# Kernel tuning notes

Measured on AMD Instinct MI355X. Metric: run time of the kernel, lower is better.

The kernel has to match this reference:

```python
"""Hybrid decoder block: parallel gated token mixers (multi-scale causal pooling + multi-head latent attention) followed by a dense SwiGLU FFN.

Inputs:  x (BATCH, SEQ, D_MODEL) float32, positions (BATCH, SEQ) int32, plus per-layer parameters stacked on a leading DEPTH axis.
Output:  (BATCH, SEQ, D_MODEL) float32.

Per layer:
  h   = RMSNorm(x)
  [c_q | c_kv | k_rope | u_pool | gate_logits] = h @ w_in          (one combined input projection)
  y_pool = PoolMixer(u_pool) @ w_pool_o                               (D_MODEL wide)
  y_attn = MLA(c_q, c_kv, k_rope) @ w_attn_o                          (D_MODEL wide)
  g_pool, g_attn = sigmoid(gate_logits + b_gate)                      (per-channel gates)
  x  = x + (g_pool * y_pool + g_attn * y_attn) @ w_out                (one output projection)
  x  = x + SwiGLU(RMSNorm(x))
"""
import jax, jax.numpy as jnp
from jax import lax
import numpy as np

D_MODEL = 2048
BATCH = 2
SEQ = 4096
DEPTH = 1

N_HEADS = 16
QK_NOPE_DIM = 128
QK_ROPE_DIM = 64
QK_HEAD_DIM = QK_NOPE_DIM + QK_ROPE_DIM
V_HEAD_DIM = 128
Q_LORA_RANK = 512
KV_LORA_RANK = 512
ROPE_THETA = 10000.0
Q_BLOCK = 128
POOL_WINDOWS = (2, 4, 8, 16)
POOL_GROUPS = 4
POOL_GROUP_DIM = D_MODEL // 8
POOL_WIDTH = POOL_GROUPS * POOL_GROUP_DIM
N_BRANCHES = 2
D_FF = (8 * D_MODEL + 3 * 256 - 1) // (3 * 256) * 256
EPS = 1e-6

IN_SPLITS = (Q_LORA_RANK, KV_LORA_RANK, QK_ROPE_DIM, POOL_WIDTH, N_BRANCHES * D_MODEL)
D_IN = sum(IN_SPLITS)


def rmsnorm(x, g):
    x32 = x.astype(jnp.float32)
    inv = lax.rsqrt(jnp.mean(x32 * x32, axis=-1, keepdims=True) + EPS)
    return (x32 * inv).astype(x.dtype) * g


def apply_rope(t, positions):
    half = QK_ROPE_DIM // 2
    inv_freq = ROPE_THETA ** (-jnp.arange(half, dtype=jnp.float32) / half)
    ang = positions.astype(jnp.float32)[..., None] * inv_freq
    cos = jnp.cos(ang)[:, :, None, :]
    sin = jnp.sin(ang)[:, :, None, :]
    t32 = t.astype(jnp.float32)
    t1, t2 = t32[..., :half], t32[..., half:]
    out = jnp.concatenate([t1 * cos - t2 * sin, t2 * cos + t1 * sin], axis=-1)
    return out.astype(t.dtype)


def causal_multiscale_pool(u):
    B, S, _ = u.shape
    ug = u.reshape(B, S, POOL_GROUPS, POOL_GROUP_DIM)
    cs = jnp.cumsum(ug.astype(jnp.float32), axis=1)
    cs = jnp.pad(cs, ((0, 0), (1, 0), (0, 0), (0, 0)))
    t = jnp.arange(S)
    outs = []
    for g, w in enumerate(POOL_WINDOWS):
        cs_g = cs[:, :, g]
        lo = jnp.maximum(t + 1 - w, 0)
        window_sum = cs_g[:, t + 1] - cs_g[:, lo]
        count = (t + 1 - lo).astype(jnp.float32)
        outs.append(window_sum / count[None, :, None] - ug[:, :, g].astype(jnp.float32))
    return jnp.stack(outs, axis=2).astype(u.dtype)


def causal_block_attention(q, k, v):
    B, S, H, Dq = q.shape
    nb = S // Q_BLOCK
    qb = q.reshape(B, nb, Q_BLOCK, H, Dq).transpose(1, 0, 2, 3, 4)
    kpos = jnp.arange(S)
    scale = QK_HEAD_DIM ** -0.5

    def one_block(args):
        i, qi = args
        s = jnp.einsum('bqhd,bkhd->bhqk', qi, k, preferred_element_type=jnp.float32) * scale
        qpos = i * Q_BLOCK + jnp.arange(Q_BLOCK)
        mask = kpos[None, :] <= qpos[:, None]
        s = jnp.where(mask[None, None], s, -jnp.inf)
        p = jax.nn.softmax(s, axis=-1).astype(v.dtype)
        return jnp.einsum('bhqk,bkhd->bqhd', p, v)

    out = lax.map(one_block, (jnp.arange(nb), qb))
    return out.transpose(1, 0, 2, 3, 4).reshape(B, S, H, v.shape[-1])


def setup_inputs(seed: int = 0) -> dict:
    key = jax.random.key(seed)
    ks = jax.random.split(key, 24)

    def w(k, shape, fan_in):
        return jax.random.normal(k, shape, jnp.float32) * fan_in ** -0.5

    def gain(k, shape):
        return 1.0 + 0.02 * jax.random.normal(k, shape, jnp.float32)

    L = DEPTH
    return {
        "x": jax.random.normal(ks[0], (BATCH, SEQ, D_MODEL), jnp.float32),
        "positions": jnp.broadcast_to(jnp.arange(SEQ, dtype=jnp.int32), (BATCH, SEQ)),
        "attn_norm_g": gain(ks[1], (L, D_MODEL)),
        "w_in": w(ks[2], (L, D_MODEL, D_IN), D_MODEL),
        "b_gate": 0.02 * jax.random.normal(ks[3], (L, N_BRANCHES * D_MODEL), jnp.float32),
        "q_a_norm_g": gain(ks[4], (L, Q_LORA_RANK)),
        "w_q_b": w(ks[5], (L, Q_LORA_RANK, N_HEADS * QK_HEAD_DIM), Q_LORA_RANK),
        "kv_a_norm_g": gain(ks[6], (L, KV_LORA_RANK)),
        "w_kv_b": w(ks[7], (L, KV_LORA_RANK, N_HEADS * (QK_NOPE_DIM + V_HEAD_DIM)), KV_LORA_RANK),
        "q_norm_g": gain(ks[8], (L, QK_HEAD_DIM)),
        "k_norm_g": gain(ks[9], (L, QK_HEAD_DIM)),
        "w_attn_o": w(ks[10], (L, N_HEADS * V_HEAD_DIM, D_MODEL), N_HEADS * V_HEAD_DIM),
        "w_pool_grp": w(ks[11], (L, POOL_GROUPS, POOL_GROUP_DIM, POOL_GROUP_DIM), POOL_GROUP_DIM),
        "pool_scale": gain(ks[12], (L, POOL_GROUPS, POOL_GROUP_DIM)),
        "w_pool_o": w(ks[13], (L, POOL_WIDTH, D_MODEL), POOL_WIDTH),
        "w_out": w(ks[14], (L, D_MODEL, D_MODEL), D_MODEL),
        "ffn_norm_g": gain(ks[15], (L, D_MODEL)),
        "w_ffn_gate": w(ks[16], (L, D_MODEL, D_FF), D_MODEL),
        "w_ffn_up": w(ks[17], (L, D_MODEL, D_FF), D_MODEL),
        "w_ffn_down": w(ks[18], (L, D_FF, D_MODEL), D_FF),
    }


def reference(x, positions, attn_norm_g, w_in, b_gate, q_a_norm_g, w_q_b, kv_a_norm_g, w_kv_b,
              q_norm_g, k_norm_g, w_attn_o, w_pool_grp, pool_scale, w_pool_o, w_out,
              ffn_norm_g, w_ffn_gate, w_ffn_up, w_ffn_down):
    B, S, _ = x.shape
    offsets = list(np.cumsum(IN_SPLITS)[:-1])
    for l in range(DEPTH):
        h = rmsnorm(x, attn_norm_g[l])
        proj = h @ w_in[l]
        c_q, c_kv, k_rope, u_pool, gate_logits = jnp.split(proj, offsets, axis=-1)
        gates = jax.nn.sigmoid(gate_logits + b_gate[l])
        g_pool, g_attn = gates[..., :D_MODEL], gates[..., D_MODEL:]

        pooled = causal_multiscale_pool(u_pool)
        pooled = jnp.einsum('bsgc,gcd->bsgd', pooled, w_pool_grp[l]) * pool_scale[l]
        y_pool = pooled.reshape(B, S, POOL_WIDTH) @ w_pool_o[l]

        q = (rmsnorm(c_q, q_a_norm_g[l]) @ w_q_b[l]).reshape(B, S, N_HEADS, QK_HEAD_DIM)
        kv = (rmsnorm(c_kv, kv_a_norm_g[l]) @ w_kv_b[l]).reshape(B, S, N_HEADS, QK_NOPE_DIM + V_HEAD_DIM)
        k_nope, v = kv[..., :QK_NOPE_DIM], kv[..., QK_NOPE_DIM:]
        k_rope_h = jnp.broadcast_to(k_rope[:, :, None, :], (B, S, N_HEADS, QK_ROPE_DIM))
        k = jnp.concatenate([k_nope, k_rope_h], axis=-1)
        q = rmsnorm(q, q_norm_g[l])
        k = rmsnorm(k, k_norm_g[l])
        q = jnp.concatenate([q[..., :QK_NOPE_DIM], apply_rope(q[..., QK_NOPE_DIM:], positions)], axis=-1)
        k = jnp.concatenate([k[..., :QK_NOPE_DIM], apply_rope(k[..., QK_NOPE_DIM:], positions)], axis=-1)
        attn = causal_block_attention(q, k, v)
        y_attn = attn.reshape(B, S, N_HEADS * V_HEAD_DIM) @ w_attn_o[l]

        mixed = g_pool * y_pool + g_attn * y_attn
        x = x + mixed @ w_out[l]

        h2 = rmsnorm(x, ffn_norm_g[l])
        x = x + (jax.nn.silu(h2 @ w_ffn_gate[l]) * (h2 @ w_ffn_up[l])) @ w_ffn_down[l]
    return x
```

## Files before the change

kernel.hip:

```cpp
#include <hip/hip_runtime.h>
#include <hip/hip_cooperative_groups.h>
#include <cstdio>
#include <cstdint>
namespace cg = cooperative_groups;

#ifndef MK_N_LAUNCHES
#define MK_N_LAUNCHES 1
#endif

namespace pg8 {
#define PG8_LAS __attribute__((address_space(3)))
typedef unsigned short bf16_t;
typedef short bf16x8 __attribute__((ext_vector_type(8)));
typedef float f32x4 __attribute__((ext_vector_type(4)));
typedef unsigned u32x4 __attribute__((ext_vector_type(4)));
constexpr int BM = 256, BK = 64, HALF = 128, HTB = HALF * BK * 2, STAGE_BYTES = 8 * HTB, NXCD = 8, WGM = 8;

__host__ __device__ __forceinline__ int lds_byte(int r, int c) { const int st = (r >> 4) * 2 + (c >> 5), rr = r & 15, cc = c & 31, ob = rr * 64 + cc * 2; return st * 1024 + (ob ^ (((ob >> 9) & 1) << 5)); }
__host__ __device__ __forceinline__ void stage_rc(int b, int& R, int& C) { const int st = b / 1024, sb = b % 1024, swz = sb ^ (((sb >> 9) & 1) << 5); R = (st >> 1) * 16 + swz / 64; C = (st & 1) * 32 + (swz % 64) / 2; }
__host__ __device__ __forceinline__ int perm32(int rho) { const int n = rho >> 4, i = rho & 15; return 8 * (i >> 2) + 4 * n + (i & 3); }

struct Unit { int pm, pn; };
struct Gemm { const bf16_t* A; const bf16_t* Bt; int M, N, K, lda, ldb, a_pn_step; };

// ... 160 lines not shown
            PG8_WAIT_V(8); PG8_WAIT_L(0); PG8_BAR; PG8_MMA(0, 0, At, B0); PG8_MMA(0, 1, At, B1); PG8_BAR; PG8_SCHED;
            PG8_LDA(At, 0, 1); PG8_STAGE(PG8_SB(0, 0), b2, voffB); PG8_STAGE(PG8_SB(0, 1), b2 + hstepB, voffB); PG8_STAGE(PG8_SA(0, 0), a2, voffA);
            PG8_WAIT_V(8); PG8_WAIT_L(0); PG8_BAR; PG8_MMA(1, 0, At, B0); PG8_MMA(1, 1, At, B1); PG8_BAR; PG8_SCHED;
            PG8_LDB(B0, 1, 0); PG8_LDB(B1, 1, 1); PG8_SCHED; PG8_LDA(At, 1, 0); PG8_STAGE(PG8_SA(0, 1), a2 + hstepA, voffA);
            PG8_WAIT_V(8); PG8_WAIT_L(0); PG8_BAR; PG8_MMA(0, 0, At, B0); PG8_MMA(0, 1, At, B1); PG8_BAR; PG8_SCHED;
            PG8_LDA(At, 1, 1); PG8_STAGE(PG8_SB(1, 0), b3, voffB); PG8_STAGE(PG8_SB(1, 1), b3 + hstepB, voffB); PG8_STAGE(PG8_SA(1, 0), a3, voffA);
            PG8_WAIT_V(8); PG8_WAIT_L(0); PG8_BAR; PG8_MMA(1, 0, At, B0); PG8_MMA(1, 1, At, B1); PG8_BAR; PG8_SCHED;
        }
        if constexpr (ALIGN_EPI) { if (wr == 0) PG8_BAR; }
        E(acc, cur, wr, wc, fr, fq);
        if (!has_next) break;
#pragma unroll
        for (int a = 0; a < 2; ++a)
#pragma unroll
            for (int b = 0; b < 2; ++b)
#pragma unroll
                for (int m = 0; m < 4; ++m)
#pragma unroll
                    for (int n = 0; n < 2; ++n) acc[a][b][m][n] = (f32x4){0.f, 0.f, 0.f, 0.f};
        cur = nxt; cA = nA; cB = nB; ++ui;
        if constexpr (ALIGN_EPI) { if (wr == 1) PG8_BAR; }
    }
    PG8_WAIT_V(0);
    if constexpr (!ALIGN_EPI) { if (wr == 0) PG8_BAR; }
    PG8_BAR;
#undef PG8_SA
#undef PG8_SB
#undef PG8_STAGE
#undef PG8_LDA
#undef PG8_LDB
#undef PG8_MMA
#undef PG8_WAIT_V
#undef PG8_WAIT_L
#undef PG8_BAR
#undef PG8_SCHED
}
}

constexpr int BATCH = 2, SEQ = 4096, DM = 2048, M = BATCH * SEQ;
constexpr int NH = 16, DQK = 192, DNOPE = 128, DROPE = 64, DV = 128, QLORA = 512, KVLORA = 512;
constexpr int POOLW = 1024, DIN = 6208, DIN_PAD = 6400, DFF = 5632;
constexpr float EPS = 1e-6f;
constexpr int NWAVES = 8;

typedef unsigned short bf16;
typedef unsigned v4u __attribute__((ext_vector_type(4)));
typedef unsigned v2u __attribute__((ext_vector_type(2)));
typedef float f32x4 __attribute__((ext_vector_type(4)));
typedef short bf16x8 __attribute__((ext_vector_type(8)));
typedef short s16x4 __attribute__((ext_vector_type(4)));
typedef float f32x16 __attribute__((ext_vector_type(16)));
#define LAS __attribute__((address_space(3)))
#define LDS_WAIT() asm volatile("s_waitcnt lgkmcnt(0)" ::: "memory")

constexpr size_t MiB = 1u << 20;
constexpr size_t WS_WAO = 1 * MiB, WS_WOUT = 9 * MiB, WS_WPO = 17 * MiB, WS_WQB = 21 * MiB, WS_WKVB = 24 * MiB, WS_WPG = 28 * MiB, WS_KR = 29 * MiB;
constexpr size_t WS_G = 31 * MiB;
constexpr size_t WS_WIN = 95 * MiB, WS_XN = 120 * MiB, WS_C1 = 152 * MiB, WS_U = 184 * MiB;
constexpr size_t WS_Q = 95 * MiB, WS_K = 143 * MiB, WS_V = 191 * MiB, WS_CN = 223 * MiB, WS_POOLED = 239 * MiB, WS_PG = 255 * MiB;
constexpr size_t WS_MP = 223 * MiB, WS_O = 255 * MiB, WS_MIXED = 95 * MiB, WS_X1 = 127 * MiB, WS_H2 = 95 * MiB;
constexpr size_t WS_WGU = 191 * MiB, WS_WDN = 235 * MiB, WS_ACT = 1 * MiB;
constexpr size_t WS_END = 296 * MiB, WS_BAR = 512 * 1024;
constexpr int SV_BGATE = 0, SV_QAG = 4096, SV_KVAG = 4608, SV_QNG = 5120, SV_KNG = 5376, SV_PSC = 5632, SV_FNG = 6656, SV_POS = 8704, SV_END = 8704 + 8192;

constexpr int LDS_BYTES = 147456;

__device__ __forceinline__ unsigned cvtpk(float lo, float hi) { return pg8::cvt_pk_bf16(lo, hi); }
__device__ __forceinline__ float bflo(unsigned w) { return __uint_as_float(w << 16); }
__device__ __forceinline__ float bfhi(unsigned w) { return __uint_as_float(w & 0xffff0000u); }
__device__ __forceinline__ float wave_sum(float v) {
#pragma unroll
    for (int o = 1; o < 64; o <<= 1) v += __shfl_xor(v, o);
    return v;
}

__device__ __forceinline__ int dst_row(int mode, int n0) {
    if (mode == 1) { if (n0 < 1024) return n0; if (n0 < 1088) return 6144 + (n0 - 1024); if (n0 < 2112) return 1024 + (n0 - 1088); return 2048 + (n0 - 2112); }
    if (mode == 2) return (n0 >> 7) * 256 + (n0 & 127);
    if (mode == 3) return (n0 >> 7) * 256 + 128 + (n0 & 127);
    return n0;
}
__device__ __forceinline__ void transpose_item(const float* W, int K, int N, bf16* WT, int mode, int row_off, LAS float* scr, int item, int lane) {
    const int nblk = N / 32, kb = item / nblk, nb = item % nblk, k0 = 64 * kb, n0 = 32 * nb;
#pragma unroll 8
    for (int i = 0; i < 32; ++i) { const int kk = 2 * i + (lane >> 5); scr[kk * 33 + (lane & 31)] = W[(size_t)(k0 + kk) * N + n0 + (lane & 31)]; }
    LDS_WAIT(); asm volatile("" ::: "memory");
    const int c = lane & 7, dr = row_off + dst_row(mode, n0);
#pragma unroll
    for (int j = 0; j < 4; ++j) { const int n = (lane >> 3) + 8 * j; const LAS float* s = scr + (8 * c) * 33 + n;
        v4u o; o.x = cvtpk(s[0 * 33], s[1 * 33]); o.y = cvtpk(s[2 * 33], s[3 * 33]); o.z = cvtpk(s[4 * 33], s[5 * 33]); o.w = cvtpk(s[6 * 33], s[7 * 33]);
        *(v4u*)(WT + (size_t)(dr + n) * K + k0 + 8 * c) = o; }
    LDS_WAIT(); asm volatile("" ::: "memory");
}

__device__ __forceinline__ void rms_row_2048(const float* xrow, const float* g, bf16* orow, int lane) {
    const f32x4* xr = (const f32x4*)xrow + lane; const f32x4* gr = (const f32x4*)g + lane;
    f32x4 v[8]; float s = 0.f;
#pragma unroll
    for (int j = 0; j < 8; ++j) { v[j] = xr[64 * j]; s += (v[j].x * v[j].x + v[j].y * v[j].y) + (v[j].z * v[j].z + v[j].w * v[j].w); }
    const float inv = 1.0f / sqrtf(wave_sum(s) * (1.f / 2048.f) + EPS);
    v2u* o8 = (v2u*)orow + lane;
#pragma unroll
    for (int j = 0; j < 8; ++j) { const f32x4 gv = gr[64 * j]; v2u o; o.x = cvtpk(v[j].x * inv * gv.x, v[j].y * inv * gv.y); o.y = cvtpk(v[j].z * inv * gv.z, v[j].w * inv * gv.w); o8[64 * j] = o; }
}

namespace att {
constexpr int QBLK = 32, KVBLK = 64, QB = 256;
constexpr int SHM_V = KVBLK * DV * 2, SHM_K = KVBLK * DQK * 2;
constexpr int OFF_V = 0, OFF_K = 2 * SHM_V, OFF_WS = OFF_K + 2 * SHM_K;
constexpr float SCALE = 0.07216878364870322f;
constexpr float THR = 8.f;
#define KSWZ(row, colB) ((row) * 384 + ((colB) ^ (((row) & 7) << 4)))
#define SBAR() __builtin_amdgcn_sched_barrier(0)
__device__ __forceinline__ int v_st(int k, int c) { const int kk = (k & ~0xC) | ((k & 4) << 1) | ((k & 8) >> 1); return ((kk >> 3) * 4 + (c >> 5)) * 512 + ((kk & 7) * 32 + (c & 31)) * 2; }
__device__ __forceinline__ int v_rd_base(int lane) { return ((lane & 3) << 3) | (((lane >> 2) & 3) << 6) | (((lane >> 4) & 1) << 5) | (((lane >> 5) & 1) << 8); }
__device__ __forceinline__ int crow(int r, int hi) { return (r & 3) + 8 * (r >> 2) + 4 * hi; }
__device__ __forceinline__ void mask_tile(f32x16& p0, f32x16& p1, int dq) {
    const float NEG = -__builtin_inff();
#pragma unroll
    for (int r = 0; r < 16; ++r) {
        const int c = (r & 3) + 8 * (r >> 2);
        if (dq - c < 0) p0[r] = NEG;
        if (dq - c - 32 < 0) p1[r] = NEG;
    }
}
__device__ __forceinline__ void partialSM(f32x16& p0, f32x16& p1, float& m_reg, float& mn, float& alpha) {
    float pmax = p0[0];
#pragma unroll
    for (int r = 1; r < 16; ++r) pmax = fmaxf(pmax, p0[r]);
#pragma unroll
    for (int r = 0; r < 16; ++r) pmax = fmaxf(pmax, p1[r]);
    { auto rr = __builtin_amdgcn_permlane32_swap(__float_as_uint(pmax), __float_as_uint(pmax), false, false);
      pmax = fmaxf(__uint_as_float(rr[0]), __uint_as_float(rr[1])); }
    constexpr float C2 = 1.4426950408889634f * SCALE;
    if (__builtin_expect(__all((pmax - m_reg) * SCALE <= THR), 1)) { mn = m_reg; alpha = 1.f; }
    else { mn = fmaxf(m_reg, pmax); alpha = __builtin_amdgcn_exp2f((m_reg - mn) * C2); m_reg = mn; }
    const float mnL = -mn * C2;
#pragma unroll
    for (int r = 0; r < 16; ++r) p0[r] = fmaf(p0[r], C2, mnL);
#pragma unroll
    for (int r = 0; r < 16; ++r) p1[r] = fmaf(p1[r], C2, mnL);
#pragma unroll
    for (int r = 0; r < 16; ++r) p0[r] = __builtin_amdgcn_exp2f(p0[r]);
}
__device__ __forceinline__ void finishSM(f32x16& p0, f32x16& p1, float alpha, float& l_reg, bf16x8& pa0, bf16x8& pa1, bf16x8& pa2, bf16x8& pa3) {
#pragma unroll
    for (int r = 0; r < 16; ++r) p1[r] = __builtin_amdgcn_exp2f(p1[r]);
    float ps = 0;
#pragma unroll
    for (int r = 0; r < 16; ++r) ps += p0[r];
#pragma unroll
    for (int r = 0; r < 16; ++r) ps += p1[r];
    { auto rr = __builtin_amdgcn_permlane32_swap(__float_as_uint(ps), __float_as_uint(ps), false, false);
      ps = __uint_as_float(rr[0]) + __uint_as_float(rr[1]); }
    l_reg = l_reg * alpha + ps;
#define PK4(P, B_, OUT) do { unsigned a0 = cvtpk(P[B_+0], P[B_+1]), a1 = cvtpk(P[B_+2], P[B_+3]);                          \
        unsigned b0 = cvtpk(P[B_+4], P[B_+5]), b1 = cvtpk(P[B_+6], P[B_+7]);                                             \
        auto r0 = __builtin_amdgcn_permlane32_swap(a0, b0, false, false); auto r1 = __builtin_amdgcn_permlane32_swap(a1, b1, false, false); \
        v4u w = {r0[0], r1[0], r0[1], r1[1]}; OUT = *reinterpret_cast<bf16x8*>(&w); } while (0)
    PK4(p0, 0, pa0); PK4(p0, 8, pa1); PK4(p1, 0, pa2); PK4(p1, 8, pa3);
#undef PK4
}
__device__ __forceinline__ void qkt(f32x16& p0, f32x16& p1, const char* Kb, int r32, int hi, const bf16x8* qr) {
    p0 = f32x16{}; p1 = f32x16{};
    const char* kb[4];
#pragma unroll
    for (int dd = 0; dd < 4; ++dd) kb[dd] = Kb + KSWZ(r32, (dd * 16 + hi * 8) * 2);
#pragma unroll
// ... 8 lines not shown
#define PV_D0(d0) do { s16x4 l0, l1, l2, l3, h0, h1, h2, h3; constexpr int b_ = (d0) * 512; \
        TRRD(l0, b_); TRRD(h0, b_ + 2048); TRRD(l1, b_ + 4096); TRRD(h1, b_ + 6144); TRRD(l2, b_ + 8192); TRRD(h2, b_ + 10240); TRRD(l3, b_ + 12288); TRRD(h3, b_ + 14336); \
        asm volatile("s_waitcnt lgkmcnt(0)" ::: "memory"); SBAR(); \
        o[d0] = __builtin_amdgcn_mfma_f32_32x32x16_bf16(pa0, (bf16x8){l0[0], l0[1], l0[2], l0[3], h0[0], h0[1], h0[2], h0[3]}, o[d0], 0, 0, 0);   \
        o[d0] = __builtin_amdgcn_mfma_f32_32x32x16_bf16(pa1, (bf16x8){l1[0], l1[1], l1[2], l1[3], h1[0], h1[1], h1[2], h1[3]}, o[d0], 0, 0, 0);   \
        o[d0] = __builtin_amdgcn_mfma_f32_32x32x16_bf16(pa2, (bf16x8){l2[0], l2[1], l2[2], l2[3], h2[0], h2[1], h2[2], h2[3]}, o[d0], 0, 0, 0);   \
        o[d0] = __builtin_amdgcn_mfma_f32_32x32x16_bf16(pa3, (bf16x8){l3[0], l3[1], l3[2], l3[3], h3[0], h3[1], h3[2], h3[3]}, o[d0], 0, 0, 0); } while (0)
    PV_D0(0); PV_D0(1); PV_D0(2); PV_D0(3);
#undef PV_D0
#undef TRRD
}
__device__ __forceinline__ void attn_unit(int b, int h, int qb, const bf16* Q, const bf16* K, const bf16* V, bf16* O, char* lds) {
    const int tid = threadIdx.x, wid = __builtin_amdgcn_readfirstlane(tid >> 6), lane = tid & 63, r32 = lane & 31, hi = lane >> 5;
    const size_t rowb = (size_t)b * SEQ;
    const int q0 = qb * QB, qlo = q0 + wid * QBLK;
    const int NT = (q0 + QB) / KVBLK;
    char* V_lds = lds + OFF_V; char* K_lds = lds + OFF_K;
    float* ws = (float*)(lds + OFF_WS) + wid * 64; float* li_l = ws; float* al_l = ws + 32;
    int koff[3], kws[3];
#pragma unroll
    for (int i = 0; i < 3; ++i) { const int c = tid + 512 * i, kr_ = c / 24, kc_ = c % 24; koff[i] = kr_ * 3072 + kc_ * 8; kws[i] = KSWZ(kr_, kc_ * 16); }
    const int sr = tid >> 4, sc = (tid & 15) * 8, vst0 = v_st(sr, sc), vst1 = v_st(32 + sr, sc);
    const bf16* Kh = K + rowb * 3072 + h * DQK; const bf16* Vh = V + rowb * 2048 + h * DV + (size_t)sr * 2048 + sc;
    bf16x8 sk[3];
#define KLOAD(k0) do { _Pragma("unroll") for (int i = 0; i < 3; ++i) sk[i] = *(const bf16x8*)(Kh + (size_t)(k0) * 3072 + koff[i]); } while (0)
#define KWRITE(bf) do { _Pragma("unroll") for (int i = 0; i < 3; ++i) *(bf16x8*)(K_lds + (bf) * SHM_K + kws[i]) = sk[i]; } while (0)
#define VLOAD(k0) do { sk[0] = *(const bf16x8*)(Vh + (size_t)(k0) * 2048); sk[1] = *(const bf16x8*)(Vh + (size_t)((k0) + 32) * 2048); } while (0)
#define VWRITE(bf) do { *(bf16x8*)(V_lds + (bf) * SHM_V + vst0) = sk[0]; *(bf16x8*)(V_lds + (bf) * SHM_V + vst1) = sk[1]; } while (0)
    KLOAD(0);
    bf16x8 qr[12];
    { const bf16* Qp = Q + (rowb + qlo + r32) * 3072 + h * DQK + hi * 8;
#pragma unroll
      for (int d0 = 0; d0 < 12; ++d0) qr[d0] = *(const bf16x8*)(Qp + d0 * 16); }
    asm volatile("s_waitcnt vmcnt(0)" ::: "memory");
    KWRITE(0); SBAR(); VLOAD(0);
    asm volatile("s_waitcnt vmcnt(0)" ::: "memory");
    VWRITE(0);
    __syncthreads();
    float m_reg = -1e30f, l_reg = 0.f; f32x16 o[4] = {};
    const int vbase = (int)(uintptr_t)V_lds + v_rd_base(lane);
    const int qm = qlo + r32 - 4 * hi;
    for (int t = 0; t < NT; ++t) {
        const int cur = t & 1, kb_ = t * KVBLK;
        if (t + 1 < NT) KLOAD((t + 1) * KVBLK);
        SBAR();
        f32x16 p0, p1; float mn, alpha; bf16x8 pa0, pa1, pa2, pa3;
        qkt(p0, p1, K_lds + cur * SHM_K, r32, hi, qr);
        if (kb_ + KVBLK - 1 > qlo) mask_tile(p0, p1, qm - kb_);
        partialSM(p0, p1, m_reg, mn, alpha);
        finishSM(p0, p1, alpha, l_reg, pa0, pa1, pa2, pa3);
        if (__any(alpha < 1.f)) { if (hi == 0) al_l[r32] = alpha; asm volatile("s_waitcnt lgkmcnt(0)" ::: "memory");
#pragma unroll
            for (int d_ = 0; d_ < 4; ++d_)
#pragma unroll
                for (int r = 0; r < 16; ++r) o[d_][r] *= al_l[crow(r, hi)]; }
        SBAR();
        if (t + 1 < NT) { asm volatile("s_waitcnt vmcnt(0)" ::: "memory"); KWRITE(cur ^ 1); SBAR(); VLOAD((t + 1) * KVBLK); }
        SBAR();
        pv_tile(o, vbase + cur * SHM_V, pa0, pa1, pa2, pa3);
        if (t + 1 < NT) { asm volatile("s_waitcnt vmcnt(0)" ::: "memory"); VWRITE(cur ^ 1); }
        __syncthreads();
    }
    if (hi == 0) li_l[r32] = l_reg; asm volatile("s_waitcnt lgkmcnt(0)" ::: "memory");
    float rli[16];
#pragma unroll
    for (int r = 0; r < 16; ++r) rli[r] = __builtin_amdgcn_rcpf(li_l[crow(r, hi)]);
    bf16* Ow = O + (rowb + qlo) * 2048 + h * DV;
#pragma unroll
    for (int r = 0; r < 16; ++r) { const int orow = crow(r, hi);
#pragma unroll
        for (int d0 = 0; d0 < 4; ++d0) { const float v = o[d0][r] * rli[r];
            const float vn = __shfl_xor(v, 1);
            if ((r32 & 1) == 0) *(unsigned*)(Ow + (size_t)orow * 2048 + d0 * 32 + r32) = cvtpk(v, vn); } }
    __syncthreads();
#undef KLOAD
#undef KWRITE
#undef VLOAD
#undef VWRITE
}
#undef SBAR
}

struct Args { const float* in[20]; float* out; unsigned char* ws; int ph_lo, ph_hi, coop, pad; };
__device__ __forceinline__ void grid_bar(unsigned* ctr, unsigned target) {
    asm volatile("s_waitcnt vmcnt(0)" ::: "memory");
    __syncthreads();
    if (threadIdx.x == 0) {
        __builtin_amdgcn_fence(__ATOMIC_RELEASE, "agent");
        asm volatile("s_waitcnt vmcnt(0)" ::: "memory");
        __hip_atomic_fetch_add(ctr, 1u, __ATOMIC_RELAXED, __HIP_MEMORY_SCOPE_AGENT);
        while (__hip_atomic_load(ctr, __ATOMIC_RELAXED, __HIP_MEMORY_SCOPE_AGENT) < target) __builtin_amdgcn_s_sleep(2);
        __builtin_amdgcn_fence(__ATOMIC_ACQUIRE, "agent");
        asm volatile("s_waitcnt vmcnt(0)" ::: "memory");
    }
    __syncthreads();
}
constexpr int NPH = 11;

__global__ void __launch_bounds__(NWAVES * 64, 2) mega_fwd(Args args) {
    extern __shared__ __attribute__((aligned(16))) unsigned char lds[];
    LAS unsigned char* ldsl = (LAS unsigned char*)lds;
    const int tid = threadIdx.x, lane = tid & 63, wave = __builtin_amdgcn_readfirstlane(tid >> 6);
    const int G = gridDim.x, bx = blockIdx.x;
    const int vcu = (G % 8 == 0) ? (bx % 8) * (G / 8) + bx / 8 : bx;
    const int gw = vcu * NWAVES + wave, NGW = G * NWAVES;
    unsigned char* ws = args.ws;
    const float* const* kin = (const float* const*)__builtin_amdgcn_kernarg_segment_ptr();
    const float* svec = (const float*)ws;
    const float* b_gate = svec + SV_BGATE; const float* q_a_norm_g = svec + SV_QAG; const float* kv_a_norm_g = svec + SV_KVAG; const float* q_norm_g = svec + SV_QNG;
    const float* k_norm_g = svec + SV_KNG; const float* pool_scale = svec + SV_PSC; const float* ffn_norm_g = svec + SV_FNG; const int* positions = (const int*)(svec + SV_POS);
    bf16* WIN_T = (bf16*)(ws + WS_WIN); bf16* WQB_T = (bf16*)(ws + WS_WQB); bf16* WKVB_T = (bf16*)(ws + WS_WKVB); bf16* WPG_T = (bf16*)(ws + WS_WPG);
    bf16* WPO_T = (bf16*)(ws + WS_WPO); bf16* WAO_T = (bf16*)(ws + WS_WAO); bf16* WOUT_T = (bf16*)(ws + WS_WOUT); bf16* WGU_T = (bf16*)(ws + WS_WGU); bf16* WDN_T = (bf16*)(ws + WS_WDN);
    bf16* XN = (bf16*)(ws + WS_XN); float* C1 = (float*)(ws + WS_C1); float* KR = (float*)(ws + WS_KR); bf16* U = (bf16*)(ws + WS_U); bf16* Gt = (bf16*)(ws + WS_G);
    bf16* CN = (bf16*)(ws + WS_CN); bf16* POOLED = (bf16*)(ws + WS_POOLED); bf16* Qb = (bf16*)(ws + WS_Q); bf16* Kb = (bf16*)(ws + WS_K); bf16* Vb = (bf16*)(ws + WS_V);
    bf16* PG = (bf16*)(ws + WS_PG); bf16* MP = (bf16*)(ws + WS_MP); bf16* Ob = (bf16*)(ws + WS_O); bf16* MIXED = (bf16*)(ws + WS_MIXED);
    float* X1 = (float*)(ws + WS_X1); bf16* H2 = (bf16*)(ws + WS_H2); bf16* ACT = (bf16*)(ws + WS_ACT);

    const int lo = args.ph_lo, hi_ph = args.ph_hi;
#ifndef PHMASK
#define PHMASK 0x7ff
#endif
#define IN(k) (((PHMASK >> (k)) & 1) && lo <= (k) && (k) < hi_ph)
#define SEAM(k) do { if (IN(k) && IN((k) + 1)) { unsigned char* w2_ = args.ws; asm volatile("" : "+s"(w2_)); grid_bar((unsigned*)(w2_ + WS_BAR), (unsigned)G * ++bar_n); } } while (0)
    unsigned bar_n = 0;
    if (args.coop) cg::this_grid().sync();
    LAS float* scr = (LAS float*)(ldsl + wave * 16384);

    if (IN(0)) {
        { float* sv = (float*)ws; const int gt = bx * (NWAVES * 64) + tid, GT = G * NWAVES * 64;
          for (int i = gt; i < SV_END; i += GT) { int idx, off, lim = 1 << 30;
              if (i < SV_QAG) { idx = 4; off = SV_BGATE; } else if (i < SV_KVAG) { idx = 5; off = SV_QAG; } else if (i < SV_QNG) { idx = 7; off = SV_KVAG; }
              else if (i < SV_KNG) { idx = 9; off = SV_QNG; lim = 192; } else if (i < SV_PSC) { idx = 10; off = SV_KNG; lim = 192; }
              else if (i < SV_FNG) { idx = 13; off = SV_PSC; } else if (i < SV_POS) { idx = 16; off = SV_FNG; } else { idx = 1; off = SV_POS; }
              const float* src = kin[idx]; sv[i] = (i - off < lim) ? src[i - off] : 0.f; } }
        constexpr int I_IN = (DM / 64) * (DIN / 32), I_QB = (QLORA / 64) * (NH * DQK / 32), I_KVB = (KVLORA / 64) * (NH * 256 / 32), I_PG = (256 / 64) * (256 / 32),
                      I_PO = (POOLW / 64) * (DM / 32), I_AO = (DM / 64) * (DM / 32), I_OUT = I_AO;
        constexpr int NITEMS = I_IN + I_QB + I_KVB + 4 * I_PG + I_PO + I_AO + I_OUT;
        for (int it = gw; it < NITEMS; it += NGW) {
            int r = it, idx, Kd, Nd, mode = 0, roff = 0; size_t dsto, srco = 0;
            if (r < I_IN) { idx = 3; Kd = DM; Nd = DIN; mode = 1; dsto = WS_WIN; }
            else if ((r -= I_IN) < I_QB) { idx = 6; Kd = QLORA; Nd = NH * DQK; dsto = WS_WQB; }
            else if ((r -= I_QB) < I_KVB) { idx = 8; Kd = KVLORA; Nd = NH * 256; dsto = WS_WKVB; }
            else if ((r -= I_KVB) < 4 * I_PG) { const int g = r / I_PG; r = r % I_PG; idx = 12; Kd = 256; Nd = 256; dsto = WS_WPG; roff = g * 256; srco = (size_t)g * 65536; }
            else if ((r -= 4 * I_PG) < I_PO) { idx = 14; Kd = POOLW; Nd = DM; dsto = WS_WPO; }
            else if ((r -= I_PO) < I_AO) { idx = 11; Kd = DM; Nd = DM; dsto = WS_WAO; }
            else { r -= I_AO; idx = 15; Kd = DM; Nd = DM; dsto = WS_WOUT; }
            transpose_item(kin[idx] + srco, Kd, Nd, (bf16*)(ws + dsto), mode, roff, scr, r, lane);
        }
        { v4u* z = (v4u*)(WIN_T + (size_t)DIN * DM); const int nz = (DIN_PAD - DIN) * DM / 8;
          for (int i = gw * 64 + lane; i < nz; i += NGW * 64) z[i] = (v4u){0u, 0u, 0u, 0u}; }
        { const float* x = kin[0]; const float* attn_norm_g = kin[2];
          for (int m = gw; m < M; m += NGW) rms_row_2048(x + (size_t)m * DM, attn_norm_g, XN + (size_t)m * DM, lane); }
    }
    SEAM(0);
    if (IN(1)) {
        pg8::Gemm g{XN, WIN_T, M, DIN_PAD, DM, DM, DM, 0}; pg8::StaticOrder S; S.init(M, DIN_PAD, G, bx);
        pg8::EpiIn E{C1, U, Gt, KR, b_gate};
        pg8::gemm_phase<pg8::EpiIn, pg8::StaticOrder, false>(ldsl, g, S, E);
    }
    SEAM(1);
    if (IN(2)) {
        for (int m = gw; m < M; m += NGW) {
            const f32x4* c = (const f32x4*)(C1 + (size_t)m * 1024) + lane; f32x4 v[4]; float sq = 0.f, skv = 0.f;
#pragma unroll
            for (int j = 0; j < 4; ++j) { v[j] = c[64 * j]; const float s = (v[j].x * v[j].x + v[j].y * v[j].y) + (v[j].z * v[j].z + v[j].w * v[j].w); if (j < 2) sq += s; else skv += s; }
            const float iq = 1.0f / sqrtf(wave_sum(sq) * (1.f / 512.f) + EPS), ikv = 1.0f / sqrtf(wave_sum(skv) * (1.f / 512.f) + EPS);
            v2u* o8 = (v2u*)(CN + (size_t)m * 1024) + lane;
#pragma unroll
            for (int j = 0; j < 4; ++j) { const f32x4 gv = (j < 2) ? ((const f32x4*)q_a_norm_g)[lane + 64 * j] : ((const f32x4*)kv_a_norm_g)[lane + 64 * (j - 2)]; const float iv = (j < 2) ? iq : ikv;
                v2u o; o.x = cvtpk(v[j].x * iv * gv.x, v[j].y * iv * gv.y); o.y = cvtpk(v[j].z * iv * gv.z, v[j].w * iv * gv.w); o8[64 * j] = o; }
        }
        for (int m = gw; m < M; m += NGW) {
            const int s = m & (SEQ - 1);
#pragma unroll
            for (int jj = 0; jj < 2; ++jj) {
                const int col = 8 * lane + 512 * jj, grp = col >> 8, w = 2 << grp; const int cnt = (s + 1 < w) ? s + 1 : w;
                float a[8]; float u0[8];
#pragma unroll
                for (int e = 0; e < 8; ++e) a[e] = 0.f;
                for (int d = 0; d < 16; ++d) {
                    if (d < cnt) { const v4u q = *(const v4u*)(U + (size_t)(m - d) * 1024 + col);
                        const float f[8] = {bflo(q.x), bfhi(q.x), bflo(q.y), bfhi(q.y), bflo(q.z), bfhi(q.z), bflo(q.w), bfhi(q.w)};
#pragma unroll
                        for (int e = 0; e < 8; ++e) { a[e] += f[e]; if (d == 0) u0[e] = f[e]; } }
                }
                const float rc = 1.0f / (float)cnt;
                v4u o; o.x = cvtpk(a[0] * rc - u0[0], a[1] * rc - u0[1]); o.y = cvtpk(a[2] * rc - u0[2], a[3] * rc - u0[3]);
                o.z = cvtpk(a[4] * rc - u0[4], a[5] * rc - u0[5]); o.w = cvtpk(a[6] * rc - u0[6], a[7] * rc - u0[7]);
                *(v4u*)(POOLED + (size_t)m * 1024 + col) = o;
            }
        }
    }
    SEAM(2);
    if (IN(3)) {
        { pg8::Gemm g{CN, WQB_T, M, NH * DQK, QLORA, 1024, QLORA, 0}; pg8::StaticOrder S; S.init(M, NH * DQK, G, bx);
          pg8::EpiBf16 E{Qb, 3072}; pg8::gemm_phase<pg8::EpiBf16, pg8::StaticOrder>(ldsl, g, S, E); }
        { pg8::Gemm g{CN + 512, WKVB_T, M, NH * 256, KVLORA, 1024, KVLORA, 0}; pg8::StaticOrder S; S.init(M, NH * 256, G, bx);
          pg8::EpiKV E{Kb, Vb}; pg8::gemm_phase<pg8::EpiKV, pg8::StaticOrder>(ldsl, g, S, E); }
        { pg8::Gemm g{POOLED, WPG_T, M, POOLW, 256, 1024, 256, 256}; pg8::StaticOrder S; S.init(M, POOLW, G, (bx + 128) % G);
          pg8::EpiScale E{PG, 1024, pool_scale}; pg8::gemm_phase<pg8::EpiScale, pg8::StaticOrder, false>(ldsl, g, S, E); }
    }
    SEAM(3);
    if (IN(4)) {
        for (int m = gw; m < M; m += NGW) {
            const float pos = (float)positions[m];
            const int sub = lane & 3, h = lane >> 2;
            float cs[8], sn[8];
#pragma unroll
            for (int j = 0; j < 8; ++j) { const int i = 8 * sub + j; const float invf = __builtin_amdgcn_exp2f(-(float)i * (13.287712379549449f / 32.f));
                const float ang = pos * invf; const float k = rintf(ang * 0.15915494309189535f);
                float r = fmaf(-k, 6.2831854820251465f, ang); r = fmaf(-k, -1.7484555e-7f, r);
                sn[j] = __sinf(r); cs[j] = __cosf(r); }
#pragma unroll
            for (int which = 0; which < 2; ++which) {
                bf16* base = (which == 0 ? Qb : Kb) + (size_t)m * 3072 + h * DQK;
                const float* gn = (which == 0) ? q_norm_g : k_norm_g;
                float nv[32], rl[8], rh[8]; float ss = 0.f;
#pragma unroll
                for (int jj = 0; jj < 4; ++jj) { const v4u q = *(const v4u*)(base + 32 * sub + 8 * jj);
                    nv[8 * jj + 0] = bflo(q.x); nv[8 * jj + 1] = bfhi(q.x); nv[8 * jj + 2] = bflo(q.y); nv[8 * jj + 3] = bfhi(q.y);
                    nv[8 * jj + 4] = bflo(q.z); nv[8 * jj + 5] = bfhi(q.z); nv[8 * jj + 6] = bflo(q.w); nv[8 * jj + 7] = bfhi(q.w); }
                if (which == 0) {
                    const v4u a = *(const v4u*)(base + 128 + 8 * sub), b = *(const v4u*)(base + 160 + 8 * sub);
                    rl[0] = bflo(a.x); rl[1] = bfhi(a.x); rl[2] = bflo(a.y); rl[3] = bfhi(a.y); rl[4] = bflo(a.z); rl[5] = bfhi(a.z); rl[6] = bflo(a.w); rl[7] = bfhi(a.w);
                    rh[0] = bflo(b.x); rh[1] = bfhi(b.x); rh[2] = bflo(b.y); rh[3] = bfhi(b.y); rh[4] = bflo(b.z); rh[5] = bfhi(b.z); rh[6] = bflo(b.w); rh[7] = bfhi(b.w);
                } else {
                    const f32x4 a0 = *(const f32x4*)(KR + (size_t)m * 64 + 8 * sub), a1 = *(const f32x4*)(KR + (size_t)m * 64 + 8 * sub + 4);
                    const f32x4 b0 = *(const f32x4*)(KR + (size_t)m * 64 + 32 + 8 * sub), b1 = *(const f32x4*)(KR + (size_t)m * 64 + 32 + 8 * sub + 4);
                    rl[0] = a0.x; rl[1] = a0.y; rl[2] = a0.z; rl[3] = a0.w; rl[4] = a1.x; rl[5] = a1.y; rl[6] = a1.z; rl[7] = a1.w;
                    rh[0] = b0.x; rh[1] = b0.y; rh[2] = b0.z; rh[3] = b0.w; rh[4] = b1.x; rh[5] = b1.y; rh[6] = b1.z; rh[7] = b1.w;
                }
#pragma unroll
                for (int e = 0; e < 32; ++e) ss += nv[e] * nv[e];
#pragma unroll
                for (int e = 0; e < 8; ++e) ss += rl[e] * rl[e] + rh[e] * rh[e];
                ss += __shfl_xor(ss, 1); ss += __shfl_xor(ss, 2);
                const float inv = 1.0f / sqrtf(ss * (1.f / 192.f) + EPS);
#pragma unroll
                for (int jj = 0; jj < 4; ++jj) { const f32x4 g0 = *(const f32x4*)(gn + 32 * sub + 8 * jj), g1 = *(const f32x4*)(gn + 32 * sub + 8 * jj + 4);
                    v4u o; o.x = cvtpk(nv[8 * jj + 0] * inv * g0.x, nv[8 * jj + 1] * inv * g0.y); o.y = cvtpk(nv[8 * jj + 2] * inv * g0.z, nv[8 * jj + 3] * inv * g0.w);
                    o.z = cvtpk(nv[8 * jj + 4] * inv * g1.x, nv[8 * jj + 5] * inv * g1.y); o.w = cvtpk(nv[8 * jj + 6] * inv * g1.z, nv[8 * jj + 7] * inv * g1.w);
                    *(v4u*)(base + 32 * sub + 8 * jj) = o; }
                float ol[8], oh[8];
#pragma unroll
                for (int e = 0; e < 8; ++e) { const float a = rl[e] * inv * gn[128 + 8 * sub + e], b = rh[e] * inv * gn[160 + 8 * sub + e];
                    ol[e] = a * cs[e] - b * sn[e]; oh[e] = b * cs[e] + a * sn[e]; }
                v4u o1, o2; o1.x = cvtpk(ol[0], ol[1]); o1.y = cvtpk(ol[2], ol[3]); o1.z = cvtpk(ol[4], ol[5]); o1.w = cvtpk(ol[6], ol[7]);
                o2.x = cvtpk(oh[0], oh[1]); o2.y = cvtpk(oh[2], oh[3]); o2.z = cvtpk(oh[4], oh[5]); o2.w = cvtpk(oh[6], oh[7]);
                *(v4u*)(base + 128 + 8 * sub) = o1; *(v4u*)(base + 160 + 8 * sub) = o2;
            }
        }
        { pg8::Gemm g{PG, WPO_T, M, DM, POOLW, POOLW, POOLW, 0}; pg8::StaticOrder S; S.init(M, DM, G, bx);
          pg8::EpiGate<false> E{MP, Gt, nullptr, 0}; pg8::gemm_phase<pg8::EpiGate<false>, pg8::StaticOrder, false>(ldsl, g, S, E); }
    }
    SEAM(4);
    if (IN(5)) {
        const int npair = BATCH * NH * 8;
        for (int p = vcu; p < npair; p += G) {
            const int bh = p >> 3, s = p & 7;
            att::attn_unit(bh / NH, bh % NH, 15 - s, Qb, Kb, Vb, Ob, (char*)lds);
            att::attn_unit(bh / NH, bh % NH, s, Qb, Kb, Vb, Ob, (char*)lds);
        }
    }
    SEAM(5);
    if (IN(6)) {
        pg8::Gemm g{Ob, WAO_T, M, DM, DM, DM, DM, 0}; pg8::StaticOrder S; S.init(M, DM, G, bx);
        pg8::EpiGate<true> E{MIXED, Gt, MP, 2048}; pg8::gemm_phase<pg8::EpiGate<true>, pg8::StaticOrder, false>(ldsl, g, S, E);
    }
    SEAM(6);
    if (IN(7)) {
        pg8::Gemm g{MIXED, WOUT_T, M, DM, DM, DM, DM, 0}; pg8::StaticOrder S; S.init(M, DM, G, bx);
        pg8::EpiRes E{kin[0], X1, DM}; pg8::gemm_phase<pg8::EpiRes, pg8::StaticOrder, false>(ldsl, g, S, E);
    }
    SEAM(7);
    if (IN(8)) {
        for (int m = gw; m < M; m += NGW) rms_row_2048(X1 + (size_t)m * DM, ffn_norm_g, H2 + (size_t)m * DM, lane);
        constexpr int I_G = (DM / 64) * (DFF / 32), I_D = (DFF / 64) * (DM / 32);
        for (int it = gw; it < 2 * I_G + I_D; it += NGW) {
            int r = it, idx, Kd = DM, Nd = DFF, mode; size_t dsto = WS_WGU;
            if (r < I_G) { idx = 17; mode = 2; } else if ((r -= I_G) < I_G) { idx = 18; mode = 3; } else { r -= I_G; idx = 19; mode = 0; Kd = DFF; Nd = DM; dsto = WS_WDN; }
            transpose_item(kin[idx], Kd, Nd, (bf16*)(ws + dsto), mode, 0, scr, r, lane);
        }
    }
    SEAM(8);
    if (IN(9)) {
        pg8::Gemm g{H2, WGU_T, M, 2 * DFF, DM, DM, DM, 0}; pg8::StaticOrder S; S.init(M, 2 * DFF, G, bx);
        pg8::EpiSwiGLU E{ACT, DFF}; pg8::gemm_phase<pg8::EpiSwiGLU, pg8::StaticOrder>(ldsl, g, S, E);
    }
    SEAM(9);
    if (IN(10)) {
        pg8::Gemm g{ACT, WDN_T, M, DM, DFF, DFF, DFF, 0}; pg8::StaticOrder S; S.init(M, DM, G, bx);
        pg8::EpiRes E{X1, args.out, DM}; pg8::gemm_phase<pg8::EpiRes, pg8::StaticOrder, false>(ldsl, g, S, E);
    }
#undef IN
#undef SEAM
}

extern "C" void kernel_launch(void* const* d_in, const int* in_sizes, int n_in, void* d_out, int out_size, void* d_ws, size_t ws_size, hipStream_t stream) {
    static int grid = 0;
    if (grid == 0) {
        if (n_in != 20 || out_size != M * DM || ws_size < WS_END) { fprintf(stderr, "kernel_launch: unexpected shapes (n_in %d, out %d, ws %zu)\n", n_in, out_size, ws_size); grid = -1; return; }
        int dev = 0, cus = 0, per_cu = 0;
        (void)hipGetDevice(&dev); (void)hipDeviceGetAttribute(&cus, hipDeviceAttributeMultiprocessorCount, dev);
        if (hipFuncSetAttribute((const void*)mega_fwd, hipFuncAttributeMaxDynamicSharedMemorySize, LDS_BYTES) != hipSuccess) { fprintf(stderr, "kernel_launch: hipFuncSetAttribute failed\n"); grid = -1; return; }
        if (hipOccupancyMaxActiveBlocksPerMultiprocessor(&per_cu, (const void*)mega_fwd, NWAVES * 64, LDS_BYTES) != hipSuccess || per_cu < 1) { fprintf(stderr, "kernel_launch: occupancy query says %d\n", per_cu); per_cu = 1; }
        (void)hipGetLastError();
        grid = cus > 0 ? cus : 256;
    }
    if (grid < 0) return;
    Args a{};
    for (int i = 0; i < 20; ++i) a.in[i] = (const float*)d_in[i];
    a.out = (float*)d_out; a.ws = (unsigned char*)d_ws;
    if (MK_N_LAUNCHES == 1) {
        a.ph_lo = 0; a.ph_hi = NPH; a.coop = 1;
        (void)hipMemsetAsync((char*)d_ws + WS_BAR, 0, 256, stream);
        void* kargs[] = {&a};
        hipError_t e = hipLaunchCooperativeKernel((const void*)mega_fwd, dim3(grid), dim3(NWAVES * 64), kargs, LDS_BYTES, stream);
        if (e != hipSuccess) fprintf(stderr, "kernel_launch: cooperative launch failed: %s (grid %d)\n", hipGetErrorString(e), grid);
    } else {
        for (int p = 0; p < NPH; ++p) {
            a.ph_lo = p; a.ph_hi = p + 1;
            hipLaunchKernelGGL(mega_fwd, dim3(grid), dim3(NWAVES * 64), LDS_BYTES, stream, a);
        }
    }
}
```

Before: 1.494 ms.

## Use hierarchical per-XCD grid barrier and tweak GEMM templates and transpose loads

Replaces the flat atomic grid barrier with a two-level barrier: workgroups first synchronise per XCD via per-XCD counters and generation words, then one leader per XCD synchronises globally. It also removes the initial cooperative grid sync, adds timeout escape logic, and enlarges the memset of the barrier region. Several GEMM phases switch to the default gemm_phase template argument instead of false. The weight transpose now batches 32 loads into registers before writing LDS, and the pooling loop is fully unrolled. The hierarchy is meant to cut cross-XCD atomic contention at each of the ten phase seams, at the cost of more complex barrier logic and an LDS-held XCD count.

```diff
diff --git a/kernel.hip b/kernel.hip
--- a/kernel.hip
+++ b/kernel.hip
@@ -266,8 +266,11 @@
 }
 __device__ __forceinline__ void transpose_item(const float* W, int K, int N, bf16* WT, int mode, int row_off, LAS float* scr, int item, int lane) {
     const int nblk = N / 32, kb = item / nblk, nb = item % nblk, k0 = 64 * kb, n0 = 32 * nb;
-#pragma unroll 8
-    for (int i = 0; i < 32; ++i) { const int kk = 2 * i + (lane >> 5); scr[kk * 33 + (lane & 31)] = W[(size_t)(k0 + kk) * N + n0 + (lane & 31)]; }
+    { float tv[32]; const float* wp = W + (size_t)(k0 + (lane >> 5)) * N + n0 + (lane & 31);
+#pragma unroll
+      for (int i = 0; i < 32; ++i) tv[i] = wp[(size_t)(2 * i) * N];
+#pragma unroll
+      for (int i = 0; i < 32; ++i) scr[(2 * i + (lane >> 5)) * 33 + (lane & 31)] = tv[i]; }
     LDS_WAIT(); asm volatile("" ::: "memory");
     const int c = lane & 7, dr = row_off + dst_row(mode, n0);
 #pragma unroll
@@ -442,16 +445,57 @@
 }
 
 struct Args { const float* in[20]; float* out; unsigned char* ws; int ph_lo, ph_hi, coop, pad; };
-__device__ __forceinline__ void grid_bar(unsigned* ctr, unsigned target) {
+#define XB_TMO      128
+#define XB_XCNT(j)  (256  + 64 * (j))
+#define XB_XSUB(j)  (1280 + 64 * (j))
+#define XB_XGEN(j)  (2304 + 64 * (j))
+#define XB_TOP      3328
+#define XB_TOPGEN   3392
+#define XCD_BAR_WORDS 3456
+#define XB_SPIN_CAP (1u << 20)
+__device__ __forceinline__ unsigned xb_ld(unsigned* p)              { return __hip_atomic_load(p, __ATOMIC_RELAXED, __HIP_MEMORY_SCOPE_AGENT); }
+__device__ __forceinline__ unsigned xb_add(unsigned* p, unsigned v) { return __hip_atomic_fetch_add(p, v, __ATOMIC_RELAXED, __HIP_MEMORY_SCOPE_AGENT); }
+__device__ __forceinline__ unsigned xb_xcc_id() { return (unsigned)__builtin_amdgcn_s_getreg((3 << 11) | 20) & 0xFu; }
+#define XB_SPIN(cond, bar) do { unsigned _sp = 0; while (cond) { __builtin_amdgcn_s_sleep(1); \
+    if ((++_sp & 255u) == 0u) { if (xb_ld(&(bar)[XB_TMO])) break; if (_sp > XB_SPIN_CAP) { atomicAdd(&(bar)[XB_TMO], 1u); break; } } } } while (0)
+__device__ __forceinline__ void xcd_barrier_complete(unsigned* bar, unsigned x, unsigned& nloc, unsigned& nx) {
+    const unsigned G = gridDim.x;
+    unsigned sum, cnt, mine, sp = 0u;
+    for (;;) {
+        sum = 0u; cnt = 0u; mine = 0u;
+#pragma unroll
+        for (unsigned j = 0; j < 16; ++j) { const unsigned c = xb_ld(&bar[XB_XCNT(j)]); sum += c; cnt += (c > 0u) ? 1u : 0u; mine = (j == x) ? c : mine; }
+        if (sum == G) break;
+        __builtin_amdgcn_s_sleep(1);
+        if ((++sp & 255u) == 0u) { if (xb_ld(&bar[XB_TMO])) break; if (sp > XB_SPIN_CAP) { atomicAdd(&bar[XB_TMO], 1u); break; } }
+    }
+    nloc = mine > 0u ? mine : 1u; nx = cnt > 0u ? cnt : 1u;
+}
+__device__ __forceinline__ void grid_bar(unsigned* bar, volatile LAS unsigned* st) {
     asm volatile("s_waitcnt vmcnt(0)" ::: "memory");
     __syncthreads();
     if (threadIdx.x == 0) {
-        __builtin_amdgcn_fence(__ATOMIC_RELEASE, "agent");
-        asm volatile("s_waitcnt vmcnt(0)" ::: "memory");
-        __hip_atomic_fetch_add(ctr, 1u, __ATOMIC_RELAXED, __HIP_MEMORY_SCOPE_AGENT);
-        while (__hip_atomic_load(ctr, __ATOMIC_RELAXED, __HIP_MEMORY_SCOPE_AGENT) < target) __builtin_amdgcn_s_sleep(2);
-        __builtin_amdgcn_fence(__ATOMIC_ACQUIRE, "agent");
-        asm volatile("s_waitcnt vmcnt(0)" ::: "memory");
+        const unsigned x = xb_xcc_id();
+        __builtin_amdgcn_s_waitcnt(0);
+        unsigned nloc = st[0], nx = st[1];
+        if (nloc == 0u) { xcd_barrier_complete(bar, x, nloc, nx); st[0] = nloc; st[1] = nx; }
+        const unsigned old = xb_add(&bar[XB_XSUB(x)], 1u);
+        const unsigned gen = old / nloc;
+        if (old + 1u == (gen + 1u) * nloc) {
+            __builtin_amdgcn_fence(__ATOMIC_RELEASE, "agent");
+            asm volatile("s_waitcnt vmcnt(0)" ::: "memory");
+            const unsigned og = xb_add(&bar[XB_TOP], 1u);
+            const unsigned tg = og / nx;
+            if (og + 1u == (tg + 1u) * nx) xb_add(&bar[XB_TOPGEN], 1u);
+            else XB_SPIN(xb_ld(&bar[XB_TOPGEN]) == tg, bar);
+            __builtin_amdgcn_fence(__ATOMIC_ACQUIRE, "agent");
+            xb_add(&bar[XB_XGEN(x)], 1u);
+            asm volatile("s_waitcnt vmcnt(0)" ::: "memory");
+        } else {
+            XB_SPIN(xb_ld(&bar[XB_XGEN(x)]) == gen, bar);
+            __builtin_amdgcn_fence(__ATOMIC_ACQUIRE, "agent");
+            asm volatile("s_waitcnt vmcnt(0)" ::: "memory");
+        }
     }
     __syncthreads();
 }
@@ -481,9 +525,11 @@
 #define PHMASK 0x7ff
 #endif
 #define IN(k) (((PHMASK >> (k)) & 1) && lo <= (k) && (k) < hi_ph)
-#define SEAM(k) do { if (IN(k) && IN((k) + 1)) { unsigned char* w2_ = args.ws; asm volatile("" : "+s"(w2_)); grid_bar((unsigned*)(w2_ + WS_BAR), (unsigned)G * ++bar_n); } } while (0)
-    unsigned bar_n = 0;
-    if (args.coop) cg::this_grid().sync();
+#define SEAM(k) do { if (IN(k) && IN((k) + 1)) { unsigned char* w2_ = args.ws; asm volatile("" : "+s"(w2_)); grid_bar((unsigned*)(w2_ + WS_BAR), (volatile LAS unsigned*)(ldsl + 140032)); } } while (0)
+    if (args.coop > 1) cg::this_grid().sync();
+    if (threadIdx.x < 2) ((volatile LAS unsigned*)(ldsl + 140032))[threadIdx.x] = 0u;
+    __syncthreads();
+    if (args.coop && threadIdx.x == 0) { unsigned char* w2_ = args.ws; asm volatile("" : "+s"(w2_)); (void)xb_add(&((unsigned*)(w2_ + WS_BAR))[XB_XCNT(xb_xcc_id())], 1u); }
     LAS float* scr = (LAS float*)(ldsl + wave * 16384);
 
     if (IN(0)) {
@@ -516,7 +562,7 @@
     if (IN(1)) {
         pg8::Gemm g{XN, WIN_T, M, DIN_PAD, DM, DM, DM, 0}; pg8::StaticOrder S; S.init(M, DIN_PAD, G, bx);
         pg8::EpiIn E{C1, U, Gt, KR, b_gate};
-        pg8::gemm_phase<pg8::EpiIn, pg8::StaticOrder, false>(ldsl, g, S, E);
+        pg8::gemm_phase<pg8::EpiIn, pg8::StaticOrder>(ldsl, g, S, E);
     }
     SEAM(1);
     if (IN(2)) {
@@ -538,6 +584,7 @@
                 float a[8]; float u0[8];
 #pragma unroll
                 for (int e = 0; e < 8; ++e) a[e] = 0.f;
+#pragma unroll
                 for (int d = 0; d < 16; ++d) {
                     if (d < cnt) { const v4u q = *(const v4u*)(U + (size_t)(m - d) * 1024 + col);
                         const float f[8] = {bflo(q.x), bfhi(q.x), bflo(q.y), bfhi(q.y), bflo(q.z), bfhi(q.z), bflo(q.w), bfhi(q.w)};
@@ -558,7 +605,7 @@
         { pg8::Gemm g{CN + 512, WKVB_T, M, NH * 256, KVLORA, 1024, KVLORA, 0}; pg8::StaticOrder S; S.init(M, NH * 256, G, bx);
           pg8::EpiKV E{Kb, Vb}; pg8::gemm_phase<pg8::EpiKV, pg8::StaticOrder>(ldsl, g, S, E); }
         { pg8::Gemm g{POOLED, WPG_T, M, POOLW, 256, 1024, 256, 256}; pg8::StaticOrder S; S.init(M, POOLW, G, (bx + 128) % G);
-          pg8::EpiScale E{PG, 1024, pool_scale}; pg8::gemm_phase<pg8::EpiScale, pg8::StaticOrder, false>(ldsl, g, S, E); }
+          pg8::EpiScale E{PG, 1024, pool_scale}; pg8::gemm_phase<pg8::EpiScale, pg8::StaticOrder>(ldsl, g, S, E); }
     }
     SEAM(3);
     if (IN(4)) {
@@ -611,7 +658,7 @@
             }
         }
         { pg8::Gemm g{PG, WPO_T, M, DM, POOLW, POOLW, POOLW, 0}; pg8::StaticOrder S; S.init(M, DM, G, bx);
-          pg8::EpiGate<false> E{MP, Gt, nullptr, 0}; pg8::gemm_phase<pg8::EpiGate<false>, pg8::StaticOrder, false>(ldsl, g, S, E); }
+          pg8::EpiGate<false> E{MP, Gt, nullptr, 0}; pg8::gemm_phase<pg8::EpiGate<false>, pg8::StaticOrder>(ldsl, g, S, E); }
     }
     SEAM(4);
     if (IN(5)) {
@@ -625,12 +672,12 @@
     SEAM(5);
     if (IN(6)) {
         pg8::Gemm g{Ob, WAO_T, M, DM, DM, DM, DM, 0}; pg8::StaticOrder S; S.init(M, DM, G, bx);
-        pg8::EpiGate<true> E{MIXED, Gt, MP, 2048}; pg8::gemm_phase<pg8::EpiGate<true>, pg8::StaticOrder, false>(ldsl, g, S, E);
+        pg8::EpiGate<true> E{MIXED, Gt, MP, 2048}; pg8::gemm_phase<pg8::EpiGate<true>, pg8::StaticOrder>(ldsl, g, S, E);
     }
     SEAM(6);
     if (IN(7)) {
         pg8::Gemm g{MIXED, WOUT_T, M, DM, DM, DM, DM, 0}; pg8::StaticOrder S; S.init(M, DM, G, bx);
-        pg8::EpiRes E{kin[0], X1, DM}; pg8::gemm_phase<pg8::EpiRes, pg8::StaticOrder, false>(ldsl, g, S, E);
+        pg8::EpiRes E{kin[0], X1, DM}; pg8::gemm_phase<pg8::EpiRes, pg8::StaticOrder>(ldsl, g, S, E);
     }
     SEAM(7);
     if (IN(8)) {
@@ -650,7 +697,7 @@
     SEAM(9);
     if (IN(10)) {
         pg8::Gemm g{ACT, WDN_T, M, DM, DFF, DFF, DFF, 0}; pg8::StaticOrder S; S.init(M, DM, G, bx);
-        pg8::EpiRes E{X1, args.out, DM}; pg8::gemm_phase<pg8::EpiRes, pg8::StaticOrder, false>(ldsl, g, S, E);
+        pg8::EpiRes E{X1, args.out, DM}; pg8::gemm_phase<pg8::EpiRes, pg8::StaticOrder>(ldsl, g, S, E);
     }
 #undef IN
 #undef SEAM
@@ -673,7 +720,7 @@
     a.out = (float*)d_out; a.ws = (unsigned char*)d_ws;
     if (MK_N_LAUNCHES == 1) {
         a.ph_lo = 0; a.ph_hi = NPH; a.coop = 1;
-        (void)hipMemsetAsync((char*)d_ws + WS_BAR, 0, 256, stream);
+        (void)hipMemsetAsync((char*)d_ws + WS_BAR, 0, 16384, stream);
         void* kargs[] = {&a};
         hipError_t e = hipLaunchCooperativeKernel((const void*)mega_fwd, dim3(grid), dim3(NWAVES * 64), kargs, LDS_BYTES, stream);
         if (e != hipSuccess) fprintf(stderr, "kernel_launch: cooperative launch failed: %s (grid %d)\n", hipGetErrorString(e), grid);
```

New measurement: 1.337 ms. 10.5% less time.
